# Performance work log

Measured on AMD Instinct MI355X. Metric: run time of the kernel, lower is better.

The kernel has to match this reference:

```python
import jax, jax.numpy as jnp
from jax import lax

D_MODEL = 4096
BATCH = 4
SEQ = 4096
DEPTH = 2
DEC_BATCH = 16
DEC_SEQ = 32
PAST_LEN = 2048

CHUNK = 64
MIX_DIM = D_MODEL
RWKV_HEAD = 64
RWKV_DIM = D_MODEL // 4
RWKV_HEADS = RWKV_DIM // RWKV_HEAD
RWKV_LORA = 64
RWKV_SHIFT_DIM = 3 * RWKV_DIM + 2 * RWKV_LORA
RWKV_GN_EPS = 64e-5
MLA_HEADS = 16
MLA_NOPE = 128
MLA_ROPE = 64
MLA_VHEAD = 128
MLA_DIM = MLA_HEADS * MLA_VHEAD
Q_LORA = D_MODEL // 4
KV_LORA = 512
ROPE_BASE = 10000.0
Q_BLOCK = 128
CONV_DIM = MIX_DIM - RWKV_DIM - MLA_DIM
CONV_W = 3
NORM_EPS = 1e-6
IN_COLS = (RWKV_SHIFT_DIM + RWKV_DIM + Q_LORA + KV_LORA + MLA_ROPE + MLA_DIM
           + 4 * CONV_DIM)


def rms_norm(x, g, eps=NORM_EPS):
    xf = x.astype(jnp.float32)
    y = xf * lax.rsqrt(jnp.mean(xf * xf, axis=-1, keepdims=True) + eps)
    return (y * g.astype(jnp.float32)).astype(x.dtype)


def rotary(x, pos):
    half = MLA_ROPE // 2
    freqs = ROPE_BASE ** (-jnp.arange(half, dtype=jnp.float32) / half)
    ang = pos.astype(jnp.float32)[:, None] * freqs[None, :]
    ang = ang.reshape((ang.shape[0],) + (1,) * (x.ndim - 3) + (half,))
    cos, sin = jnp.cos(ang), jnp.sin(ang)
    xf = x.astype(jnp.float32)
    x1, x2 = xf[..., :half], xf[..., half:]
    return jnp.concatenate([x1 * cos - x2 * sin, x2 * cos + x1 * sin], axis=-1).astype(x.dtype)


def split_columns(p):
    sizes = (RWKV_SHIFT_DIM, RWKV_DIM, Q_LORA, KV_LORA, MLA_ROPE, MLA_DIM,
             CONV_DIM, CONV_DIM, CONV_DIM, CONV_DIM)
    out, start = [], 0
    for s in sizes:
        out.append(p[..., start:start + s])
        start += s
    return out


def block_causal_attention(q_nope, q_rope, k_nope, k_rope, v, q_pos, k_pos):
    scale = (MLA_NOPE + MLA_ROPE) ** -0.5
    k_chunk = k_pos // CHUNK
    q_chunk = q_pos // CHUNK

    def one_block(args):
        qn, qr, qc = args
        s = (jnp.einsum('bqhd,bkhd->bhqk', qn, k_nope).astype(jnp.float32)
             + jnp.einsum('bqhd,bkd->bhqk', qr, k_rope).astype(jnp.float32)) * scale
        visible = k_chunk[None, :] <= qc[:, None]
        s = jnp.where(visible[None, None], s, -1e30)
        p = jax.nn.softmax(s, axis=-1)
        return jnp.einsum('bhqk,bkhd->bqhd', p.astype(v.dtype), v)

    B, T = q_nope.shape[:2]
    if T > Q_BLOCK and T % Q_BLOCK == 0:
        nb = T // Q_BLOCK

        def blocks(t):
            return jnp.moveaxis(t.reshape((B, nb, Q_BLOCK) + t.shape[2:]), 1, 0)

        out = lax.map(one_block, (blocks(q_nope), blocks(q_rope), q_chunk.reshape(nb, Q_BLOCK)))
        return jnp.moveaxis(out, 0, 1).reshape((B, T) + out.shape[3:])
    return one_block((q_nope, q_rope, q_chunk))


def rwkv7_scan(S0, r, w, k, v, kk, a):
    def step(S, inp):
        r_t, w_t, k_t, v_t, kk_t, a_t = inp
        sa = jnp.einsum('bhvk,bhk->bhv', S, -kk_t)
        S = (S * w_t[:, :, None, :] + sa[..., :, None] * (kk_t * a_t)[..., None, :]
             + v_t[..., :, None] * k_t[..., None, :])
        o = jnp.einsum('bhvk,bhk->bhv', S, r_t)
        return S, o

    xs = tuple(jnp.moveaxis(t, 1, 0) for t in (r, w, k, v, kk, a))
    S, o = lax.scan(step, S0, xs)
    return S, jnp.moveaxis(o, 0, 1)


def mixer_layer(x, c, rw_state, rw_shift, conv_buf, lat_past, kr_past,
                w_ada, b_ada, norm_g, w_in, rw_mu, rw_w0, rw_w2, rw_a0, rw_a2,
                rw_kk, rw_ka, rw_rk, rw_ln_g, rw_ln_b, mla_qnorm_g, mla_kvnorm_g,
                mla_w_uq, mla_w_uk, mla_w_uv, mla_qn_nope, mla_qn_rope,
                mla_kn_nope, mla_kn_rope, conv_w, conv_b, w_out):
    B, T, _ = x.shape
    P = lat_past.shape[1]
    f32 = jnp.float32
    q_pos = jnp.arange(P, P + T, dtype=jnp.int32)
    k_pos = jnp.arange(P + T, dtype=jnp.int32)

    mod = c @ w_ada + b_ada
    shift, scale, gate = jnp.split(mod, 3, axis=-1)
    h = rms_norm(x, norm_g) * (1 + scale[:, None]) + shift[:, None]
    proj = h @ w_in
    (rw_pre, rw_gate, cq, ckv, kr_raw, mla_gate,
     cv_b, cv_c, cv_x, cv_gate) = split_columns(proj)

    prev = jnp.concatenate([rw_shift[:, None].astype(rw_pre.dtype), rw_pre[:, :-1]], axis=1)
    xs = rw_pre + (prev - rw_pre) * rw_mu
    r = xs[..., :RWKV_DIM]
    k = xs[..., RWKV_DIM:2 * RWKV_DIM]
    v = xs[..., 2 * RWKV_DIM:3 * RWKV_DIM]
    wl = xs[..., 3 * RWKV_DIM:3 * RWKV_DIM + RWKV_LORA]
    al = xs[..., 3 * RWKV_DIM + RWKV_LORA:]
    w_log = -jax.nn.softplus(-(rw_w0 + jnp.tanh(wl) @ rw_w2).astype(f32)) - 0.5
    decay = jnp.exp(-jnp.exp(w_log))
    a = jax.nn.sigmoid((rw_a0 + al @ rw_a2).astype(f32))

    def heads(t):
        return t.astype(f32).reshape(B, T, RWKV_HEADS, RWKV_HEAD)

    kk = heads(k.astype(f32) * rw_kk.astype(f32))
    kk = kk * lax.rsqrt(jnp.sum(kk * kk, axis=-1, keepdims=True) + 1e-12)
    k_mod = k.astype(f32) * (1 + (a - 1) * rw_ka.astype(f32))
    rh, kh, vh, ah, dh = heads(r), heads(k_mod), heads(v), heads(a), heads(decay)
    new_rw_state, o = rwkv7_scan(rw_state.astype(f32), rh, dh, kh, vh, kk, ah)
    mu = jnp.mean(o, axis=-1, keepdims=True)
    var = jnp.mean(jnp.square(o - mu), axis=-1, keepdims=True)
    o = ((o - mu) * lax.rsqrt(var + RWKV_GN_EPS)).reshape(B, T, RWKV_DIM)
    o = o * rw_ln_g.astype(f32) + rw_ln_b.astype(f32)
    bonus = jnp.sum(rh * kh * rw_rk.astype(f32), axis=-1, keepdims=True) * vh
    rw_out = (o + bonus.reshape(B, T, RWKV_DIM)).astype(x.dtype) * jax.nn.silu(rw_gate)

    q = (rms_norm(cq, mla_qnorm_g) @ mla_w_uq).reshape(B, T, MLA_HEADS, MLA_NOPE + MLA_ROPE)
    q_nope = rms_norm(q[..., :MLA_NOPE], mla_qn_nope)
    q_rope = rotary(rms_norm(q[..., MLA_NOPE:], mla_qn_rope), q_pos)
    lat_new = rms_norm(ckv, mla_kvnorm_g)
    kr_new = rotary(rms_norm(kr_raw, mla_kn_rope), q_pos)
    lat_all = jnp.concatenate([lat_past.astype(lat_new.dtype), lat_new], axis=1)
    kr_all = jnp.concatenate([kr_past.astype(kr_new.dtype), kr_new], axis=1)
    k_nope = rms_norm((lat_all @ mla_w_uk).reshape(B, P + T, MLA_HEADS, MLA_NOPE), mla_kn_nope)
    v_mla = (lat_all @ mla_w_uv).reshape(B, P + T, MLA_HEADS, MLA_VHEAD)
    attn = block_causal_attention(q_nope, q_rope, k_nope, kr_all, v_mla, q_pos, k_pos)
    mla_out = attn.reshape(B, T, MLA_DIM) * jax.nn.silu(mla_gate)

    u = cv_c * cv_x
    up = jnp.concatenate([conv_buf.astype(u.dtype), u], axis=1)
    y = conv_b + up[:, 0:T] * conv_w[0]
    for j in range(1, CONV_W):
        y = y + up[:, j:j + T] * conv_w[j]
    cv_out = cv_b * y * jax.nn.silu(cv_gate)
    new_conv = up[:, T:]

    mix = jnp.concatenate([rw_out, mla_out, cv_out], axis=-1) @ w_out
    x_out = x + gate[:, None] * mix
    return x_out, lat_new, kr_new, new_rw_state.astype(x.dtype), rw_pre[:, -1], new_conv


def setup_inputs(seed: int = 0) -> dict:
    key = jax.random.key(seed)
    ks = iter(jax.random.split(key, 48))

    def nrm(shape, s):
        return s * jax.random.normal(next(ks), shape, jnp.float32)

    D = D_MODEL
    return {
        "x_prompt": nrm((BATCH, SEQ, D), 1.0),
        "x_sample": nrm((DEC_BATCH, DEC_SEQ, D), 1.0),
        "c_prompt": nrm((BATCH, D), 1.0),
        "c_sample": nrm((DEC_BATCH, D), 1.0),
        "cache_mla_latent": nrm((DEPTH, DEC_BATCH, PAST_LEN, KV_LORA), 1.0),
        "cache_mla_krope": nrm((DEPTH, DEC_BATCH, PAST_LEN, MLA_ROPE), 1.0),
        "state_rwkv": nrm((DEPTH, DEC_BATCH, RWKV_HEADS, RWKV_HEAD, RWKV_HEAD), 0.3),
        "state_rwkv_shift": nrm((DEPTH, DEC_BATCH, RWKV_SHIFT_DIM), 1.0),
        "state_conv": nrm((DEPTH, DEC_BATCH, CONV_W - 1, CONV_DIM), 1.0),
        "w_ada": nrm((DEPTH, D, 3 * D), 0.3 * D ** -0.5),
        "b_ada": nrm((DEPTH, 3 * D), 0.02),
        "norm_g": 1.0 + nrm((DEPTH, D), 0.02),
        "w_in": nrm((DEPTH, D, IN_COLS), D ** -0.5),
        "rw_mu": jax.random.uniform(next(ks), (DEPTH, RWKV_SHIFT_DIM), jnp.float32),
        "rw_w0": nrm((DEPTH, RWKV_DIM), 0.5),
        "rw_w2": nrm((DEPTH, RWKV_LORA, RWKV_DIM), 0.5 * RWKV_LORA ** -0.5),
        "rw_a0": nrm((DEPTH, RWKV_DIM), 0.5),
        "rw_a2": nrm((DEPTH, RWKV_LORA, RWKV_DIM), 0.5 * RWKV_LORA ** -0.5),
        "rw_kk": 0.85 + nrm((DEPTH, RWKV_DIM), 0.02),
        "rw_ka": 1.0 + nrm((DEPTH, RWKV_DIM), 0.02),
        "rw_rk": nrm((DEPTH, RWKV_HEADS, RWKV_HEAD), 0.1),
        "rw_ln_g": 1.0 + nrm((DEPTH, RWKV_DIM), 0.02),
        "rw_ln_b": nrm((DEPTH, RWKV_DIM), 0.02),
        "mla_qnorm_g": 1.0 + nrm((DEPTH, Q_LORA), 0.02),
        "mla_kvnorm_g": 1.0 + nrm((DEPTH, KV_LORA), 0.02),
        "mla_w_uq": nrm((DEPTH, Q_LORA, MLA_HEADS * (MLA_NOPE + MLA_ROPE)), Q_LORA ** -0.5),
        "mla_w_uk": nrm((DEPTH, KV_LORA, MLA_HEADS * MLA_NOPE), KV_LORA ** -0.5),
        "mla_w_uv": nrm((DEPTH, KV_LORA, MLA_HEADS * MLA_VHEAD), KV_LORA ** -0.5),
        "mla_qn_nope": 1.0 + nrm((DEPTH, MLA_NOPE), 0.02),
        "mla_qn_rope": 1.0 + nrm((DEPTH, MLA_ROPE), 0.02),
        "mla_kn_nope": 1.0 + nrm((DEPTH, MLA_NOPE), 0.02),
        "mla_kn_rope": 1.0 + nrm((DEPTH, MLA_ROPE), 0.02),
        "conv_w": nrm((DEPTH, CONV_W, CONV_DIM), CONV_W ** -0.5),
        "conv_b": nrm((DEPTH, CONV_DIM), 0.02),
        "w_out": nrm((DEPTH, MIX_DIM, D), MIX_DIM ** -0.5),
    }


def reference(x_prompt, x_sample, c_prompt, c_sample, cache_mla_latent, cache_mla_krope,
              state_rwkv, state_rwkv_shift, state_conv, w_ada, b_ada, norm_g, w_in,
              rw_mu, rw_w0, rw_w2, rw_a0, rw_a2, rw_kk, rw_ka, rw_rk, rw_ln_g, rw_ln_b,
              mla_qnorm_g, mla_kvnorm_g, mla_w_uq, mla_w_uk, mla_w_uv, mla_qn_nope,
              mla_qn_rope, mla_kn_nope, mla_kn_rope, conv_w, conv_b, w_out):
    yp, ys = x_prompt, x_sample
    Bp = x_prompt.shape[0]
    dt = x_prompt.dtype
    lat_p, kr_p, rw_p, sh_p, cv_p = [], [], [], [], []
    lat_s, kr_s, rw_s, sh_s, cv_s = [], [], [], [], []
    for l in range(DEPTH):
        lp = dict(w_ada=w_ada[l], b_ada=b_ada[l], norm_g=norm_g[l], w_in=w_in[l],
# ... rest of the reference not shown
```

## Files before the change

### kernel.hip

```cpp
#include <hip/hip_runtime.h>
#include <cstdio>
#include <cstdint>

#ifndef MK_N_LAUNCHES
#define MK_N_LAUNCHES 1
#endif

#ifndef PROBE_DUP
#define PROBE_DUP -1
#endif
#define REPS(k) ((PROBE_DUP) == (k) ? 2 : 1)
#ifndef ATT_PROBE
#define ATT_PROBE 0
#endif
#ifndef EN_MASK
#define EN_MASK 0xFFFF
#endif
#define EN(k) (((EN_MASK) >> (k)) & 1)
#define GAS __attribute__((address_space(1)))
#define LAS __attribute__((address_space(3)))
typedef unsigned short bf16_t;
typedef short bf16x8 __attribute__((ext_vector_type(8)));
typedef short s16x4 __attribute__((ext_vector_type(4)));
typedef float f32x2 __attribute__((ext_vector_type(2)));
// ... 176 lines not shown
                    a += __shfl_xor(a, 16); a += __shfl_xor(a, 32);
                    ss[ai][m][bj] = a; }
        PG8_LAS float* mine = xl + (wr * 4 + wc) * 256;
        if (fq == 0) {
#pragma unroll
            for (int ai = 0; ai < 2; ++ai)
#pragma unroll
                for (int m = 0; m < 4; ++m)
#pragma unroll
                    for (int bj = 0; bj < 2; ++bj) mine[((ai * 4 + m) * 2 + bj) * 16 + fr] = ss[ai][m][bj];
        }
        asm volatile("s_waitcnt lgkmcnt(0)" ::: "memory"); __builtin_amdgcn_s_barrier(); asm volatile("" ::: "memory");
        const int colh = wc * 32 + 8 * fq;
        const f32x4 g0 = *(const f32x4*)(g + colh), g1 = *(const f32x4*)(g + colh + 4);
        const int head0 = colt >> 7;
        bf16_t* base = Kn + colh;
#pragma unroll
        for (int ai = 0; ai < 2; ++ai)
#pragma unroll
            for (int m = 0; m < 4; ++m) { const size_t r = (size_t)(row0 + ai * HALF + m * 16);
#pragma unroll
                for (int bj = 0; bj < 2; ++bj) {
                    const int slot = ((ai * 4 + m) * 2 + bj) * 16 + fr;
                    const float tot = (xl[(wr * 4 + 0) * 256 + slot] + xl[(wr * 4 + 1) * 256 + slot]) + (xl[(wr * 4 + 2) * 256 + slot] + xl[(wr * 4 + 3) * 256 + slot]);
                    const float rs = rsqrtf(tot * (1.f / 128) + NORM_EPS);
                    const f32x4 v0 = acc[ai][bj][m][0] * rs * g0, v1 = acc[ai][bj][m][1] * rs * g1;
                    u32x4 w; w.x = cvtpk(v0[0], v0[1]); w.y = cvtpk(v0[2], v0[3]); w.z = cvtpk(v1[0], v1[1]); w.w = cvtpk(v1[2], v1[3]);
                    *(u32x4*)(base + ((size_t)(head0 + bj) * KROWS + r) * 128) = w; } }
    }
};
struct EpiPart {
    static constexpr bool PERM = false, AFTER_DRAIN = false;
    float* P;
    __device__ __forceinline__ void operator()(const f32x4 (&acc)[2][2][4][2], const Unit&, int wr, int wc, int fr, int fq) const {
        const int col0 = wc * 32 + 4 * fq;
#pragma unroll
        for (int ai = 0; ai < 2; ++ai)
#pragma unroll
            for (int m = 0; m < 4; ++m) { float* prow = P + (size_t)(ai * HALF + wr * 64 + m * 16 + fr) * BM + col0;
#pragma unroll
                for (int bj = 0; bj < 2; ++bj)
#pragma unroll
                    for (int n = 0; n < 2; ++n) *(f32x4*)(prow + bj * HALF + n * 16) = acc[ai][bj][m][n]; }
    }
};
struct EpiResGate {
    static constexpr bool PERM = false, AFTER_DRAIN = false;
    const float* xp; const float* xs; float* out; const float* gate;
    __device__ __forceinline__ void operator()(const f32x4 (&acc)[2][2][4][2], const Unit& u, int wr, int wc, int fr, int fq) const {
        const int col0 = u.pn * BM + wc * 32 + 4 * fq;
#pragma unroll
        for (int ai = 0; ai < 2; ++ai)
#pragma unroll
            for (int m = 0; m < 4; ++m) {
                const int r = u.pm * BM + ai * HALF + wr * 64 + m * 16 + fr;
                const int seq = r < MP ? (r >> 12) : 4 + ((r - MP) >> 5);
                const float* xr = r < MP ? xp + (size_t)r * DM : xs + (size_t)(r - MP) * DM;
                const float* gr = gate + (size_t)seq * (3 * DM);
                float* orow = out + (size_t)r * DM;
                f32x4 xv4[4], gv4[4];
#pragma unroll
                for (int q = 0; q < 4; ++q) { const int c = col0 + (q >> 1) * HALF + (q & 1) * 16; xv4[q] = *(const f32x4*)(xr + c); gv4[q] = *(const f32x4*)(gr + c); }
#pragma unroll
                for (int q = 0; q < 4; ++q) { const int c = col0 + (q >> 1) * HALF + (q & 1) * 16; *(f32x4*)(orow + c) = xv4[q] + gv4[q] * acc[ai][q >> 1][m][q & 1]; }
            }
    }
};

template <class Epi, class Sched, bool ALIGN_EPI = false, bool SP2 = false>
__device__ __forceinline__ void gemm_phase(PG8_LAS unsigned char* lds, const Gemm g, const Sched& S, const Epi& E) {
    int tid_ = threadIdx.x; asm volatile("" : "+v"(tid_));
    const int tid = tid_, wid = __builtin_amdgcn_readfirstlane(tid >> 6), lane = tid & 63, wr = wid >> 2, wc = wid & 3, fr = lane & 15, fq = lane >> 4;
    const int K = g.K, LD = g.ld ? g.ld : g.K, nt = K / BK;
    unsigned voffA[2], voffB[2];
#pragma unroll
    for (int i = 0; i < 2; ++i) { int R, C; stage_rc(tid * 16 + i * 8192, R, C); const int Rb = Epi::PERM ? ((R & ~31) + perm32(R & 31)) : R;
        voffA[i] = (unsigned)(R * LD + C) * 2u; voffB[i] = (unsigned)(Rb * LD + C) * 2u; }
    const size_t kstep = (size_t)(BK * 2);
    const size_t hstep = (size_t)HALF * LD * 2;
    const size_t tstep = 2 * hstep;
    const unsigned ldsw = (unsigned)wid * 1024u;
    const int aoff = lds_byte(wr * 64 + fr, fq * 8), boff = lds_byte(wc * 32 + fr, fq * 8);
#define PG8_SA(b, h) (((b) * 2 + (h)) * HTB)
#define PG8_SB(b, h) ((4 + (b) * 2 + (h)) * HTB)
#define PG8_STAGE(bufoff, gbase, voff) do { _Pragma("unroll") for (int _i = 0; _i < 2; ++_i) \
        __builtin_amdgcn_global_load_lds((const unsigned*)((const char*)(gbase) + (voff)[_i]), (PG8_LAS unsigned*)(lds + (bufoff) + ldsw + _i * 8192), 16, 0, 0); } while (0)
#define PG8_LDA(dst, b, h) do { _Pragma("unroll") for (int m = 0; m < 4; ++m) _Pragma("unroll") for (int k = 0; k < 2; ++k) dst[m][k] = *(const PG8_LAS bf16x8*)(lds + PG8_SA(b, h) + aoff + m * 2048 + k * 1024); } while (0)
#define PG8_LDB(dst, b, h) do { _Pragma("unroll") for (int n = 0; n < 2; ++n) _Pragma("unroll") for (int k = 0; k < 2; ++k) dst[n][k] = *(const PG8_LAS bf16x8*)(lds + PG8_SB(b, h) + boff + n * 2048 + k * 1024); } while (0)
#define PG8_MMA(ai, bj, At, Bt) do { __builtin_amdgcn_s_setprio(1); _Pragma("unroll") for (int m = 0; m < 4; ++m) _Pragma("unroll") for (int n = 0; n < 2; ++n) _Pragma("unroll") for (int k = 0; k < 2; ++k) \
        acc[ai][bj][m][n] = __builtin_amdgcn_mfma_f32_16x16x32_bf16(Bt[n][k], At[m][k], acc[ai][bj][m][n], 0, 0, 0); __builtin_amdgcn_s_setprio(0); } while (0)
#define PG8_WAIT_V(n) asm volatile("s_waitcnt vmcnt(" #n ")" ::: "memory")
#define PG8_WAIT_L(n) asm volatile("s_waitcnt lgkmcnt(" #n ")" ::: "memory")
#define PG8_BAR __builtin_amdgcn_s_barrier()
#define PG8_SCHED __builtin_amdgcn_sched_barrier(0)
    Unit cur, nxt; int ui = 0;
    if (!S.next(0, cur)) return;
    f32x4 acc[2][2][4][2];
#pragma unroll
    for (int a = 0; a < 2; ++a)
#pragma unroll
        for (int b = 0; b < 2; ++b)
#pragma unroll
            for (int m = 0; m < 4; ++m)
#pragma unroll
                for (int n = 0; n < 2; ++n) acc[a][b][m][n] = (f32x4){0.f, 0.f, 0.f, 0.f};
    bf16x8 At[4][2], B0[2][2], B1[2][2];
    const char* cA = (const char*)g.A + (size_t)cur.pm * tstep; const char* cB = (const char*)g.Bt + (size_t)cur.pn * tstep;
    S.a_ready(cur);
    if constexpr (SP2) {
        PG8_STAGE(PG8_SB(0, 0), cB, voffB); PG8_STAGE(PG8_SB(0, 1), cB + hstep, voffB); PG8_STAGE(PG8_SA(0, 0), cA, voffA); PG8_STAGE(PG8_SA(0, 1), cA + hstep, voffA);
        if (wr == 1) PG8_BAR;
        PG8_WAIT_V(2); PG8_BAR;
        PG8_STAGE(PG8_SB(1, 0), cB + kstep, voffB); PG8_STAGE(PG8_SA(1, 0), cA + kstep, voffA); PG8_STAGE(PG8_SB(1, 1), cB + hstep + kstep, voffB);
        PG8_WAIT_V(6); PG8_BAR;
    } else {
        PG8_STAGE(PG8_SB(0, 0), cB, voffB); PG8_STAGE(PG8_SA(0, 0), cA, voffA); PG8_STAGE(PG8_SB(0, 1), cB + hstep, voffB); PG8_STAGE(PG8_SA(0, 1), cA + hstep, voffA);
        if (wr == 1) PG8_BAR;
// ... 520 lines not shown
        for (int c = 0; c < nch; c += 2) {
            asm volatile("s_waitcnt lgkmcnt(0)" ::: "memory");
            RAWBAR();
            lds_ops(B, lds + slot * SLOT_B, vt, lane); slot = (slot == RING_SLOTS - 1) ? 0 : slot + 1;
            step(Z, A, ocol + (size_t)(16 * c) * RW, fq);
            asm volatile("s_waitcnt lgkmcnt(0)" ::: "memory");
            RAWBAR();
            lds_ops(A, lds + slot * SLOT_B, vt, lane); slot = (slot == RING_SLOTS - 1) ? 0 : slot + 1;
            step(Z, B, ocol + (size_t)(16 * (c + 1)) * RW, fq);
        }
#pragma unroll
        for (int mt = 0; mt < 4; ++mt) *(f32x4*)(s_out + (16 * vt + fr) * 64 + 16 * mt + 4 * fq) = Z[mt];
        asm volatile("s_waitcnt lgkmcnt(0)" : "+v"(A.ga[0][0]), "+v"(A.ra[0]) :: "memory");
        RAWBAR();
    }
#undef RAWBAR
}
#undef CHK_LW
}

constexpr int RING_BYTES = 131072;
constexpr int LDSCTL_OFF = RING_BYTES, MISC_OFF = LDSCTL_OFF + 320, XL_OFF = LDSCTL_OFF + 1024;
constexpr int LDS_BYTES = 147456;
static_assert(att::LDS_BYTES <= RING_BYTES && pg8::STAGE_BYTES <= RING_BYTES && XL_OFF + 8192 <= LDS_BYTES, "LDS map");
constexpr int NWAVES = 8, NPHASE = 16;

struct Args { const float* in[35]; float* out; unsigned char* ws; int ph_lo, ph_hi, li, pad; };

__device__ __forceinline__ void transpose_item(const float* W, int K, int N, bf16_t* WT, int row_off, LAS float* scr, int item, int lane) {
    const int nblk = N / 32, kb = item / nblk, nb = item % nblk, k0 = 64 * kb, n0 = 32 * nb;
    float tv[32];
    const float* wsrc = W + (size_t)(k0 + (lane >> 5)) * N + n0 + (lane & 31);
#pragma unroll
    for (int i = 0; i < 32; ++i) tv[i] = wsrc[(size_t)(2 * i) * N];
#pragma unroll
    for (int i = 0; i < 32; ++i) scr[(2 * i + (lane >> 5)) * 33 + (lane & 31)] = tv[i];
    asm volatile("s_waitcnt lgkmcnt(0)" ::: "memory");
    const int c = lane & 7;
#pragma unroll
    for (int j = 0; j < 4; ++j) { const int n = (lane >> 3) + 8 * j; const LAS float* s = scr + (8 * c) * 33 + n;
        u32x4 o; o.x = cvtpk(s[0 * 33], s[1 * 33]); o.y = cvtpk(s[2 * 33], s[3 * 33]); o.z = cvtpk(s[4 * 33], s[5 * 33]); o.w = cvtpk(s[6 * 33], s[7 * 33]);
        *(u32x4*)(WT + (size_t)(row_off + n0 + n) * K + k0 + 8 * c) = o; }
    asm volatile("s_waitcnt lgkmcnt(0)" ::: "memory");
}
__device__ __forceinline__ void convert_weights(const Args& a, int l, LAS unsigned char* lds, int gw, int ngw, int wave, int lane, int which, unsigned* ticket) {
    unsigned char* ws = a.ws;
    bf16_t* wtin = (bf16_t*)(ws + WS_WTIN); bf16_t* wtout = (bf16_t*)(ws + WS_WTOUT); bf16_t* wtuq = (bf16_t*)(ws + WS_WTUQ); bf16_t* wtukv = (bf16_t*)(ws + WS_WTUKV);
    const float* w_in = a.in[12] + (size_t)l * DM * IN_COLS; const float* w_out = a.in[34] + (size_t)l * DM * DM;
    const float* w_uq = a.in[25] + (size_t)l * QL * QW; const float* w_uk = a.in[26] + (size_t)l * KVL * MLAD; const float* w_uv = a.in[27] + (size_t)l * KVL * MLAD;
    LAS float* scr = (LAS float*)(lds + wave * 16384);
    constexpr int I_IN = (DM / 64) * (IN_COLS / 32), I_OUT = (DM / 64) * (DM / 32), I_UQ = (QL / 64) * (QW / 32), I_UK = (KVL / 64) * (MLAD / 32);
    const int n_in = (which & 1) ? I_IN : 0, n_out = (which & 2) ? I_OUT : 0, n_uq = (which & 4) ? I_UQ : 0, n_uk = (which & 4) ? I_UK : 0;
    const int NITEMS = n_in + n_out + n_uq + 2 * n_uk;
    int it = gw, left = 0;
    for (;; ) {
        if (ticket) {
            if (left == 0) { unsigned tk = 0; if (lane == 0) tk = __hip_atomic_fetch_add(ticket, 8u, __ATOMIC_RELAXED, __HIP_MEMORY_SCOPE_AGENT); it = (int)__builtin_amdgcn_readfirstlane(tk); left = 8; }
            else ++it;
            --left;
        }
        if (it >= NITEMS) break;
        int r = it;
        if (!ticket) it += ngw;
        if (r < n_in) { transpose_item(w_in, DM, IN_COLS, wtin, 0, scr, r, lane); continue; } r -= n_in;
        if (r < n_out) { transpose_item(w_out, DM, DM, wtout, 0, scr, r, lane); continue; } r -= n_out;
        if (r < n_uq) { transpose_item(w_uq, QL, QW, wtuq, 0, scr, r, lane); continue; } r -= n_uq;
        if (r < n_uk) { transpose_item(w_uk, KVL, MLAD, wtukv, 0, scr, r, lane); continue; } r -= n_uk;
        transpose_item(w_uv, KVL, MLAD, wtukv, MLAD, scr, r, lane);
    }
    if (which & 1) { unsigned zz; asm volatile("v_mov_b32 %0, 0" : "=v"(zz));
        for (int p = gw * 64 + lane; p < 64 * DM / 8; p += ngw * 64) *(u32x4*)(wtin + (size_t)IN_COLS * DM + (size_t)p * 8) = (u32x4){zz, zz, zz, zz}; }
}

#define PHASE_LOCALS \
    int t__ = threadIdx.x; asm volatile("" : "+v"(t__)); \
    unsigned long long z__ = 0; asm volatile("" : "+s"(z__)); \
    unsigned char* ws = args.ws + z__; float* out = args.out + z__; \
    int g__ = (int)gridDim.x, b__ = (int)blockIdx.x; asm volatile("" : "+s"(g__), "+s"(b__)); const int G = g__, bx = b__;     \
    const int tid = t__, lane = tid & 63, wave = __builtin_amdgcn_readfirstlane(tid >> 6); \
    const int gw = bx * NWAVES + wave, ngw = G * NWAVES; \
    float2* tab = (float2*)(ws + WS_TAB); float* modp = (float*)(ws + WS_MODP); float* modf = (float*)(ws + WS_MODF); float* rkdot = (float*)(ws + WS_RKDOT); \
    bf16_t* wtin = (bf16_t*)(ws + WS_WTIN); bf16_t* wtout = (bf16_t*)(ws + WS_WTOUT); bf16_t* wtuq = (bf16_t*)(ws + WS_WTUQ); bf16_t* wtukv = (bf16_t*)(ws + WS_WTUKV); \
    bf16_t* hmix = (bf16_t*)(ws + WS_HMIX); bf16_t* proj = (bf16_t*)(ws + WS_PROJ); bf16_t* Kn = (bf16_t*)(ws + WS_KN); bf16_t* Vb = (bf16_t*)(ws + WS_V); \
    char* scanrec = (char*)(ws + WS_SCAN); bf16_t* Qb = (bf16_t*)(ws + WS_Q); bf16_t* latall = (bf16_t*)(ws + WS_LAT); bf16_t* Krb = (bf16_t*)(ws + WS_KR); \
    float* obuf = (float*)(ws + WS_OBUF); bf16_t* qin = (bf16_t*)(ws + WS_QIN); \
    const float* xp = l == 0 ? args.in[0] : out + O_YP; const float* xs = l == 0 ? args.in[1] : out + O_YS; \
    const float* modf_l = modf + (size_t)l * 20 * 3 * DM; \
    (void)tid; (void)lane; (void)wave; (void)gw; (void)ngw; (void)tab; (void)modp; (void)modf; (void)rkdot; (void)wtin; (void)wtout; (void)wtuq; (void)wtukv; (void)hmix; (void)proj; (void)Kn; (void)Vb; \
    (void)scanrec; (void)Qb; (void)latall; (void)Krb; (void)obuf; (void)qin; (void)xp; (void)xs; (void)modf_l;
__global__ void __launch_bounds__(NWAVES * 64, 2) mk_fwd(Args args) {
    extern __shared__ __attribute__((aligned(16))) unsigned char lds_raw[];
    LAS unsigned char* lds = (LAS unsigned char*)lds_raw;
    volatile LAS unsigned* MISC = (volatile LAS unsigned*)(lds + MISC_OFF);
    const int G = gridDim.x, bx = blockIdx.x;
    unsigned* ctl = (unsigned*)(args.ws + WS_CTL);
    for (int u = threadIdx.x; u < (LDS_BYTES - LDSCTL_OFF) / 4; u += NWAVES * 64) ((LAS unsigned*)(lds + LDSCTL_OFF))[u] = 0u;
    __syncthreads();
    XcdBarrier bar = xcd_barrier_post(ctl + CW_BAR + args.li * XCD_BAR_WORDS, MISC + 8);
    const int lo = args.ph_lo, hi = args.ph_hi;
#define IN(k) (lo <= (k) && (k) < hi)
#define SEAM(k) do { if (IN(k) && IN((k) + 1)) xcd_barrier(bar); } while (0)

    if (IN(0) && EN(0)) {
        const int l = 0; PHASE_LOCALS
        for (int i = bx * 512 + tid; i < 4096 * 32; i += G * 512) {
            const int pos = i >> 5, fi = i & 31;
            const float ang = (float)pos * ROPE_FREQ[fi];
            double rev = (double)ang * 0.15915494309189535; rev -= __builtin_rint(rev);
            const float fr = (float)rev;
            tab[i] = make_float2(__builtin_amdgcn_cosf(fr), __builtin_amdgcn_sinf(fr));
        }
        {
            LAS float* cs = (LAS float*)lds;
            for (int w0 = bx; w0 < 256; w0 += G) {
                const int p = w0 % 24, sl = w0 / 24, np = p < 16 ? 11 : 10;
                const int lm = p / 12, cg = p % 12, col = cg * 1024 + tid * 2;
                f32x2 acc[20];
#pragma unroll
                for (int r2 = 0; r2 < 20; ++r2) acc[r2] = (f32x2){0.f, 0.f};
                for (int ch = sl; ch < 32; ch += np) {
                    const int k0 = ch * 128;
// ... 125 lines not shown
                        const bf16_t* pp = proj + (size_t)(m0 + tok - 1) * NPAD + c0; pur[tok] = *(const unsigned*)pp; puk[tok] = *(const unsigned*)(pp + RW); puv[tok] = *(const unsigned*)(pp + 2 * RW); }
                    float lw[16][2], la[16][2];
#pragma unroll
                    for (int t = 0; t < 16; ++t) { lw[t][0] = 0.f; lw[t][1] = 0.f; la[t][0] = 0.f; la[t][1] = 0.f; }
                    u32x2 wvn = *(const u32x2*)(w2pl + c0), avn = *(const u32x2*)(w2pl + (size_t)32 * RW + c0);
                    for (int ip = 0; ip < 32; ++ip) {
                        const u32x2 wv = wvn, av = avn;
                        { const int ipn = ip < 31 ? ip + 1 : 31; wvn = *(const u32x2*)(w2pl + (size_t)ipn * RW + c0); avn = *(const u32x2*)(w2pl + (size_t)(32 + ipn) * RW + c0); }
#pragma unroll
                        for (int tq = 0; tq < 4; ++tq) { const u32x4 x4 = *(LAS const u32x4*)(actP + ip * 16 + tq * 4), y4 = *(LAS const u32x4*)(actP + (32 + ip) * 16 + tq * 4);
#pragma unroll
                            for (int e = 0; e < 4; ++e) { lw[tq * 4 + e][0] = DOT2(x4[e], wv.x, lw[tq * 4 + e][0]); lw[tq * 4 + e][1] = DOT2(x4[e], wv.y, lw[tq * 4 + e][1]);
                                                          la[tq * 4 + e][0] = DOT2(y4[e], av.x, la[tq * 4 + e][0]); la[tq * 4 + e][1] = DOT2(y4[e], av.y, la[tq * 4 + e][1]); } }
                    }
                    float pr[2], pk[2], pv[2];
                    if (first) { if (smp) { pr[0] = shst[c0]; pr[1] = shst[c0 + 1]; pk[0] = shst[RW + c0]; pk[1] = shst[RW + c0 + 1]; pv[0] = shst[2 * RW + c0]; pv[1] = shst[2 * RW + c0 + 1]; }
                                 else { pr[0] = pr[1] = pk[0] = pk[1] = pv[0] = pv[1] = 0.f; } }
                    else { const unsigned ur = pur[0], uk = puk[0], uv = puv[0];
                           pr[0] = bflo(ur); pr[1] = bfhi(ur); pk[0] = bflo(uk); pk[1] = bfhi(uk); pv[0] = bflo(uv); pv[1] = bfhi(uv); }
#pragma unroll
                    for (int tok = 0; tok < 16; ++tok) {
                        const int m = m0 + tok;
                        const unsigned ur = pur[tok + 1], uk = puk[tok + 1], uv = puv[tok + 1];
                        const float cr[2] = {bflo(ur), bfhi(ur)}, ck[2] = {bflo(uk), bfhi(uk)}, cv[2] = {bflo(uv), bfhi(uv)};
                        float rr[2], kk[2], vv[2], dec[2], aa[2], kkn[2], km[2], bb[2];
                        rr[0] = cr[0] + (pr[0] - cr[0]) * mu_r.x; rr[1] = cr[1] + (pr[1] - cr[1]) * mu_r.y;
                        kk[0] = ck[0] + (pk[0] - ck[0]) * mu_k.x; kk[1] = ck[1] + (pk[1] - ck[1]) * mu_k.y;
                        vv[0] = cv[0] + (pv[0] - cv[0]) * mu_v.x; vv[1] = cv[1] + (pv[1] - cv[1]) * mu_v.y;
                        dec[0] = __expf(-0.6065306597126334f * sigmoidf_(w0v.x + lw[tok][0])); dec[1] = __expf(-0.6065306597126334f * sigmoidf_(w0v.y + lw[tok][1]));
                        aa[0] = sigmoidf_(a0v.x + la[tok][0]); aa[1] = sigmoidf_(a0v.y + la[tok][1]);
                        kkn[0] = kk[0] * kkw.x; kkn[1] = kk[1] * kkw.y;
                        const float ssq = sum32(kkn[0] * kkn[0] + kkn[1] * kkn[1]);
                        const float inv = rsqrtf(ssq + 1e-12f);
                        kkn[0] *= inv; kkn[1] *= inv;
                        km[0] = kk[0] * (1.f + (aa[0] - 1.f) * kaw.x); km[1] = kk[1] * (1.f + (aa[1] - 1.f) * kaw.y);
                        bb[0] = kkn[0] * aa[0]; bb[1] = kkn[1] * aa[1];
                        const float rkd = sum32(rr[0] * km[0] * rkw.x + rr[1] * km[1] * rkw.y);
                        if (kp == 0) rkdot[(size_t)m * 16 + h] = rkd;
                        char* rec = scanrec + (rec0 + tok) * REC;
                        *(f32x2*)(rec + kp * 8) = (f32x2){dec[0], dec[1]};
                        *(f32x2*)(rec + 256 + kp * 8) = (f32x2){kkn[0], kkn[1]};
                        *(f32x2*)(rec + 512 + kp * 8) = (f32x2){bb[0], bb[1]};
                        *(unsigned*)(rec + 768 + kp * 4) = cvtpk(rr[0], rr[1]);
                        *(unsigned*)(rec + 896 + kp * 4) = cvtpk(km[0], km[1]);
                        *(unsigned*)(rec + 1024 + kp * 4) = cvtpk(vv[0], vv[1]);
                        pr[0] = cr[0]; pr[1] = cr[1]; pk[0] = ck[0]; pk[1] = ck[1]; pv[0] = cv[0]; pv[1] = cv[1];
                    }
                }
                __syncthreads();
            }
            {
                const float* gq = args.in[23] + (size_t)l * QL; const float* gkv = args.in[24] + (size_t)l * KVL; const float* gkr = args.in[31] + (size_t)l * ROPE;
                const float* cw = args.in[32] + (size_t)l * 3 * CONVD; const float* cb = args.in[33] + (size_t)l * CONVD;
                f32x4 gq4[4]; gq4[0] = *(const f32x4*)(gq + lane * 8); gq4[1] = *(const f32x4*)(gq + lane * 8 + 4); gq4[2] = *(const f32x4*)(gq + 512 + lane * 8); gq4[3] = *(const f32x4*)(gq + 512 + lane * 8 + 4);
                const f32x4 gkv0 = *(const f32x4*)(gkv + lane * 8), gkv1 = *(const f32x4*)(gkv + lane * 8 + 4); const float gkr1 = gkr[lane];
                for (int m = gw; m < M; m += ngw) {
                    const bool smp = m >= MP;
                    const int b = smp ? ((m - MP) >> 5) : (m >> 12), t = smp ? ((m - MP) & 31) : (m & 4095);
                    const int pos = smp ? PAST + t : t;
                    const int T = smp ? DS : SEQ;
                    const size_t lrow = smp ? (size_t)MP + (size_t)b * SKEYS + PAST + t : (size_t)m;
                    float* lat_out = smp ? out + O_LATS + ((size_t)(l * DB + b) * DS + t) * KVL : out + O_LATP + ((size_t)(l * NB + b) * SEQ + t) * KVL;
                    float* kr_out = smp ? out + O_KRS + ((size_t)(l * DB + b) * DS + t) * ROPE : out + O_KRP + ((size_t)(l * NB + b) * SEQ + t) * ROPE;
                    const bf16_t* prow = proj + (size_t)m * NPAD;
                    const u32x4 rq0 = *(const u32x4*)(prow + C_CQ + lane * 8), rq1 = *(const u32x4*)(prow + C_CQ + 512 + lane * 8), rkv = *(const u32x4*)(prow + C_CKV + lane * 8);
                    const bf16_t rkr = prow[C_KR + lane];
                    u32x4 rgt[6];
#pragma unroll
                    for (int j = 0; j < 6; ++j) { const int c = j * 512 + lane * 8; rgt[j] = *(const u32x4*)(prow + (c < RW ? C_RWGATE + c : C_MGATE + (c - RW))); }
                    const bf16_t* prow1 = t >= 1 ? prow - NPAD : prow; const bf16_t* prow2 = t >= 2 ? prow - 2 * NPAD : prow;
                    u32x4 rcc[2][3], rcx[2][3], rvb[2], rvg[2];
#pragma unroll
                    for (int j = 0; j < 2; ++j) { const int c = j * 512 + lane * 8;
                        rcc[j][0] = *(const u32x4*)(prow + C_CVC + c); rcx[j][0] = *(const u32x4*)(prow + C_CVX + c);
                        rcc[j][1] = *(const u32x4*)(prow1 + C_CVC + c); rcx[j][1] = *(const u32x4*)(prow1 + C_CVX + c);
                        rcc[j][2] = *(const u32x4*)(prow2 + C_CVC + c); rcx[j][2] = *(const u32x4*)(prow2 + C_CVX + c);
                        rvb[j] = *(const u32x4*)(prow + C_CVB + c); rvg[j] = *(const u32x4*)(prow + C_CVG + c); }
                    const float2 cs = tab[pos * 32 + (lane & 31)];
                    f32x4 cbw[2][8];
#pragma unroll
                    for (int j = 0; j < 2; ++j) { const int c = j * 512 + lane * 8;
#pragma unroll
                        for (int hh = 0; hh < 2; ++hh) { cbw[j][hh] = *(const f32x4*)(cb + c + 4 * hh); cbw[j][2 + hh] = *(const f32x4*)(cw + c + 4 * hh);
                            cbw[j][4 + hh] = *(const f32x4*)(cw + CONVD + c + 4 * hh); cbw[j][6 + hh] = *(const f32x4*)(cw + 2 * CONVD + c + 4 * hh); } }
                    {
                        float f[16]; unpack8(rq0, f); unpack8(rq1, f + 8);
                        float ss = 0.f;
#pragma unroll
                        for (int e = 0; e < 16; ++e) ss += f[e] * f[e];
                        const float rstd = rsqrtf(wave_sum(ss) * (1.f / QL) + NORM_EPS);
#pragma unroll
                        for (int j = 0; j < 2; ++j) { const f32x4 g0 = gq4[2 * j], g1 = gq4[2 * j + 1];
                            float y[8];
#pragma unroll
                            for (int e = 0; e < 4; ++e) { y[e] = f[j * 8 + e] * rstd * g0[e]; y[4 + e] = f[j * 8 + 4 + e] * rstd * g1[e]; }
                            *(u32x4*)(qin + (size_t)m * QL + j * 512 + lane * 8) = pack8(y); }
                    }
                    {
                        float f[8]; unpack8(rkv, f);
                        float ss = 0.f;
#pragma unroll
                        for (int e = 0; e < 8; ++e) ss += f[e] * f[e];
                        const float rstd = rsqrtf(wave_sum(ss) * (1.f / KVL) + NORM_EPS);
                        const f32x4 g0 = gkv0, g1 = gkv1;
                        float y[8];
#pragma unroll
                        for (int e = 0; e < 4; ++e) { y[e] = f[e] * rstd * g0[e]; y[4 + e] = f[4 + e] * rstd * g1[e]; }
                        *(f32x4*)(lat_out + lane * 8) = (f32x4){y[0], y[1], y[2], y[3]}; *(f32x4*)(lat_out + lane * 8 + 4) = (f32x4){y[4], y[5], y[6], y[7]};
                        *(u32x4*)(latall + lrow * KVL + lane * 8) = pack8(y);
                    }
                    {
                        const float x = bf2f(rkr);
                        const float rstd = rsqrtf(wave_sum(x * x) * (1.f / ROPE) + NORM_EPS);
                        const float y = x * rstd * gkr1;
                        const float pt = __shfl_xor(y, 32);
                        const float o = lane < 32 ? y * cs.x - pt * cs.y : y * cs.x + pt * cs.y;
                        kr_out[lane] = o; Krb[lrow * ROPE + lane] = f2bf(o);
                    }
                    {
                        const float* cbuf = args.in[8] + (size_t)(l * DB + b) * 2 * CONVD;
                        float* cv_out = smp ? out + O_CVS + (size_t)(l * DB + b) * 2 * CONVD : out + O_CVP + (size_t)(l * NB + b) * 2 * CONVD;
#pragma unroll
                        for (int j = 0; j < 2; ++j) {
                            const int c = j * 512 + lane * 8;
                            float u0[8], u1[8], u2[8], fa[8], fb[8];
                            unpack8(rcc[j][0], fa); unpack8(rcx[j][0], fb);
#pragma unroll
                            for (int e = 0; e < 8; ++e) u0[e] = fa[e] * fb[e];
                            if (t >= 1) { unpack8(rcc[j][1], fa); unpack8(rcx[j][1], fb);
#pragma unroll
                                for (int e = 0; e < 8; ++e) u1[e] = fa[e] * fb[e]; }
                            else {
#pragma unroll
                                for (int e = 0; e < 8; ++e) u1[e] = smp ? cbuf[CONVD + c + e] : 0.f; }
                            if (t >= 2) { unpack8(rcc[j][2], fa); unpack8(rcx[j][2], fb);
#pragma unroll
                                for (int e = 0; e < 8; ++e) u2[e] = fa[e] * fb[e]; }
                            else {
#pragma unroll
                                for (int e = 0; e < 8; ++e) u2[e] = smp ? cbuf[t * CONVD + c + e] : 0.f; }
                            float vb[8], vg[8], y[8];
                            unpack8(rvb[j], vb); unpack8(rvg[j], vg);
#pragma unroll
                            for (int e = 0; e < 8; ++e) { const float yy = cbw[j][e >> 2][e & 3] + u2[e] * cbw[j][2 + (e >> 2)][e & 3] + u1[e] * cbw[j][4 + (e >> 2)][e & 3] + u0[e] * cbw[j][6 + (e >> 2)][e & 3];
                                y[e] = vb[e] * yy * siluf_(vg[e]); }
                            *(u32x4*)(hmix + (size_t)m * DM + 3072 + c) = pack8(y);
                            if (t >= T - 2) { float* co = cv_out + (size_t)(t - (T - 2)) * CONVD + c;
                                *(f32x4*)co = (f32x4){u0[0], u0[1], u0[2], u0[3]}; *(f32x4*)(co + 4) = (f32x4){u0[4], u0[5], u0[6], u0[7]}; }
                        }
                    }
#pragma unroll
                    for (int j = 0; j < 6; ++j) {
                        const int c = j * 512 + lane * 8;
                        float f[8]; unpack8(rgt[j], f);
#pragma unroll
                        for (int e = 0; e < 8; ++e) f[e] = siluf_(f[e]);
                        *(u32x4*)(hmix + (size_t)m * DM + c) = pack8(f);
                    }
                }
            }
            {
                const float* clat = args.in[4] + (size_t)l * DB * PAST * KVL; const float* ckr = args.in[5] + (size_t)l * DB * PAST * ROPE;
                if (G == 256) {
                    for (int r0 = gw; r0 < DB * PAST; r0 += 4 * 2048) {
                        f32x4 a0[4], a1[4]; float kx[4];
#pragma unroll
                        for (int q = 0; q < 4; ++q) { const int r = r0 + q * 2048;
                            a0[q] = *(const f32x4*)(clat + (size_t)r * KVL + lane * 8); a1[q] = *(const f32x4*)(clat + (size_t)r * KVL + lane * 8 + 4); kx[q] = ckr[(size_t)r * ROPE + lane]; }
#pragma unroll
                        for (int q = 0; q < 4; ++q) { const int r = r0 + q * 2048;
                            const int b = r >> 11, p = r & 2047; const size_t lrow = (size_t)MP + (size_t)b * SKEYS + p;
                            u32x4 w; w.x = cvtpk(a0[q].x, a0[q].y); w.y = cvtpk(a0[q].z, a0[q].w); w.z = cvtpk(a1[q].x, a1[q].y); w.w = cvtpk(a1[q].z, a1[q].w);
                            *(u32x4*)(latall + lrow * KVL + lane * 8) = w;
                            Krb[lrow * ROPE + lane] = f2bf(kx[q]); }
                    }
                } else {
                    for (int r = gw; r < DB * PAST; r += ngw) {
                        const int b = r >> 11, p = r & 2047; const size_t lrow = (size_t)MP + (size_t)b * SKEYS + p;
                        const f32x4 a0 = *(const f32x4*)(clat + (size_t)r * KVL + lane * 8), a1 = *(const f32x4*)(clat + (size_t)r * KVL + lane * 8 + 4);
                        u32x4 w; w.x = cvtpk(a0.x, a0.y); w.y = cvtpk(a0.z, a0.w); w.z = cvtpk(a1.x, a1.y); w.w = cvtpk(a1.z, a1.w);
                        *(u32x4*)(latall + lrow * KVL + lane * 8) = w;
                        Krb[lrow * ROPE + lane] = f2bf(ckr[(size_t)r * ROPE + lane]);
                    }
                }
            }
            for (int i = bx * 512 + tid; i < 20 * SHIFT_DIM; i += G * 512) {
                const int seq = i / SHIFT_DIM, col = i % SHIFT_DIM;
                const int mlast = seq < 4 ? seq * SEQ + SEQ - 1 : MP + (seq - 4) * DS + DS - 1;
                float* dst = seq < 4 ? out + O_SHP + (size_t)(l * NB + seq) * SHIFT_DIM : out + O_SHS + (size_t)(l * DB + (seq - 4)) * SHIFT_DIM;
                dst[col] = bf2f(proj[(size_t)mlast * NPAD + col]);
            }
        }
        SEAM(pb + 2);
        if (IN(pb + 3) && EN(5)) {
            {
                PHASE_LOCALS
                char* chkb = (char*)(ws + WS_CHK);
// ... 165 lines not shown
```

Measured before the change: 7.196 ms.

## Software-pipeline weight transpose loads and batch epilogue loads, drop hoisted norm weights

The static-schedule path of the weight conversion now prefetches the next tile's 32 loads into registers before transposing the current tile through LDS, which overlaps global load latency with LDS work. The residual-gate GEMM epilogue now issues loads for two m-rows (16 vectors) before storing, which raises memory-level parallelism. In the per-row norm/conv stage, the gamma and conv weights are no longer held in registers across the loop but are reloaded each row. This lowers register pressure at the cost of extra cached loads, while the prefetching raises register use in the other two paths.

```diff
diff --git a/kernel.hip b/kernel.hip
--- a/kernel.hip
+++ b/kernel.hip
@@ -252,17 +252,16 @@
 #pragma unroll
         for (int ai = 0; ai < 2; ++ai)
 #pragma unroll
-            for (int m = 0; m < 4; ++m) {
-                const int r = u.pm * BM + ai * HALF + wr * 64 + m * 16 + fr;
-                const int seq = r < MP ? (r >> 12) : 4 + ((r - MP) >> 5);
-                const float* xr = r < MP ? xp + (size_t)r * DM : xs + (size_t)(r - MP) * DM;
-                const float* gr = gate + (size_t)seq * (3 * DM);
-                float* orow = out + (size_t)r * DM;
-                f32x4 xv4[4], gv4[4];
-#pragma unroll
-                for (int q = 0; q < 4; ++q) { const int c = col0 + (q >> 1) * HALF + (q & 1) * 16; xv4[q] = *(const f32x4*)(xr + c); gv4[q] = *(const f32x4*)(gr + c); }
-#pragma unroll
-                for (int q = 0; q < 4; ++q) { const int c = col0 + (q >> 1) * HALF + (q & 1) * 16; *(f32x4*)(orow + c) = xv4[q] + gv4[q] * acc[ai][q >> 1][m][q & 1]; }
+            for (int mp = 0; mp < 2; ++mp) {
+                f32x4 xv8[8], gv8[8];
+#pragma unroll
+                for (int q = 0; q < 8; ++q) { const int m = 2 * mp + (q >> 2), r = u.pm * BM + ai * HALF + wr * 64 + m * 16 + fr, c = col0 + ((q >> 1) & 1) * HALF + (q & 1) * 16;
+                    const int seq = r < MP ? (r >> 12) : 4 + ((r - MP) >> 5);
+                    const float* xr = r < MP ? xp + (size_t)r * DM : xs + (size_t)(r - MP) * DM;
+                    xv8[q] = *(const f32x4*)(xr + c); gv8[q] = *(const f32x4*)(gate + (size_t)seq * (3 * DM) + c); }
+#pragma unroll
+                for (int q = 0; q < 8; ++q) { const int m = 2 * mp + (q >> 2), r = u.pm * BM + ai * HALF + wr * 64 + m * 16 + fr, c = col0 + ((q >> 1) & 1) * HALF + (q & 1) * 16;
+                    *(f32x4*)(out + (size_t)r * DM + c) = xv8[q] + gv8[q] * acc[ai][(q >> 1) & 1][m][q & 1]; }
             }
     }
 };
@@ -889,6 +888,45 @@
     constexpr int I_IN = (DM / 64) * (IN_COLS / 32), I_OUT = (DM / 64) * (DM / 32), I_UQ = (QL / 64) * (QW / 32), I_UK = (KVL / 64) * (MLAD / 32);
     const int n_in = (which & 1) ? I_IN : 0, n_out = (which & 2) ? I_OUT : 0, n_uq = (which & 4) ? I_UQ : 0, n_uk = (which & 4) ? I_UK : 0;
     const int NITEMS = n_in + n_out + n_uq + 2 * n_uk;
+    if (!ticket) {
+#define CW_DECODE(it_, W_, K_, N_, WT_, off_, r_) do { int r0_ = (it_); W_ = w_in; K_ = DM; N_ = IN_COLS; WT_ = wtin; off_ = 0; \
+            if (r0_ >= n_in) { r0_ -= n_in; W_ = w_out; K_ = DM; N_ = DM; WT_ = wtout; \
+                if (r0_ >= n_out) { r0_ -= n_out; W_ = w_uq; K_ = QL; N_ = QW; WT_ = wtuq; \
+                    if (r0_ >= n_uq) { r0_ -= n_uq; W_ = w_uk; K_ = KVL; N_ = MLAD; WT_ = wtukv; \
+                        if (r0_ >= n_uk) { r0_ -= n_uk; W_ = w_uv; off_ = MLAD; } } } } r_ = r0_; } while (0)
+#define CW_LOAD(tv_, W_, N_, r_) do { const int nblk_ = (N_) / 32, k0_ = 64 * ((r_) / nblk_), n0_ = 32 * ((r_) % nblk_); \
+            const float* wsrc_ = (W_) + (size_t)(k0_ + (lane >> 5)) * (N_) + n0_ + (lane & 31); \
+            _Pragma("unroll") for (int i = 0; i < 32; ++i) tv_[i] = wsrc_[(size_t)(2 * i) * (N_)]; } while (0)
+        if (gw < NITEMS) {
+            const float* Wc; bf16_t* WTc; int Kc, Nc, offc, rc;
+            float tv[32];
+            CW_DECODE(gw, Wc, Kc, Nc, WTc, offc, rc); CW_LOAD(tv, Wc, Nc, rc);
+#pragma unroll 1
+            for (int it = gw; it < NITEMS; it += ngw) {
+                const int itn = it + ngw < NITEMS ? it + ngw : NITEMS - 1;
+                const float* Wn; bf16_t* WTn; int Kn_, Nn, offn, rn;
+                float tn[32];
+                CW_DECODE(itn, Wn, Kn_, Nn, WTn, offn, rn); CW_LOAD(tn, Wn, Nn, rn);
+                {
+                    const int nblk = Nc / 32, k0 = 64 * (rc / nblk), n0 = 32 * (rc % nblk);
+#pragma unroll
+                    for (int i = 0; i < 32; ++i) scr[(2 * i + (lane >> 5)) * 33 + (lane & 31)] = tv[i];
+                    asm volatile("s_waitcnt lgkmcnt(0)" ::: "memory");
+                    const int c = lane & 7;
+#pragma unroll
+                    for (int j = 0; j < 4; ++j) { const int n = (lane >> 3) + 8 * j; const LAS float* sp = scr + (8 * c) * 33 + n;
+                        u32x4 o; o.x = cvtpk(sp[0 * 33], sp[1 * 33]); o.y = cvtpk(sp[2 * 33], sp[3 * 33]); o.z = cvtpk(sp[4 * 33], sp[5 * 33]); o.w = cvtpk(sp[6 * 33], sp[7 * 33]);
+                        *(u32x4*)(WTc + (size_t)(offc + n0 + n) * Kc + k0 + 8 * c) = o; }
+                    asm volatile("s_waitcnt lgkmcnt(0)" ::: "memory");
+                }
+#pragma unroll
+                for (int i = 0; i < 32; ++i) tv[i] = tn[i];
+                Wc = Wn; WTc = WTn; Kc = Kn_; Nc = Nn; offc = offn; rc = rn;
+            }
+        }
+#undef CW_DECODE
+#undef CW_LOAD
+    } else {
     int it = gw, left = 0;
     for (;; ) {
         if (ticket) {
@@ -904,6 +942,7 @@
         if (r < n_uq) { transpose_item(w_uq, QL, QW, wtuq, 0, scr, r, lane); continue; } r -= n_uq;
         if (r < n_uk) { transpose_item(w_uk, KVL, MLAD, wtukv, 0, scr, r, lane); continue; } r -= n_uk;
         transpose_item(w_uv, KVL, MLAD, wtukv, MLAD, scr, r, lane);
+    }
     }
     if (which & 1) { unsigned zz; asm volatile("v_mov_b32 %0, 0" : "=v"(zz));
         for (int p = gw * 64 + lane; p < 64 * DM / 8; p += ngw * 64) *(u32x4*)(wtin + (size_t)IN_COLS * DM + (size_t)p * 8) = (u32x4){zz, zz, zz, zz}; }
@@ -1135,8 +1174,6 @@
             {
                 const float* gq = args.in[23] + (size_t)l * QL; const float* gkv = args.in[24] + (size_t)l * KVL; const float* gkr = args.in[31] + (size_t)l * ROPE;
                 const float* cw = args.in[32] + (size_t)l * 3 * CONVD; const float* cb = args.in[33] + (size_t)l * CONVD;
-                f32x4 gq4[4]; gq4[0] = *(const f32x4*)(gq + lane * 8); gq4[1] = *(const f32x4*)(gq + lane * 8 + 4); gq4[2] = *(const f32x4*)(gq + 512 + lane * 8); gq4[3] = *(const f32x4*)(gq + 512 + lane * 8 + 4);
-                const f32x4 gkv0 = *(const f32x4*)(gkv + lane * 8), gkv1 = *(const f32x4*)(gkv + lane * 8 + 4); const float gkr1 = gkr[lane];
                 for (int m = gw; m < M; m += ngw) {
                     const bool smp = m >= MP;
                     const int b = smp ? ((m - MP) >> 5) : (m >> 12), t = smp ? ((m - MP) & 31) : (m & 4095);
@@ -1160,12 +1197,6 @@
                         rcc[j][2] = *(const u32x4*)(prow2 + C_CVC + c); rcx[j][2] = *(const u32x4*)(prow2 + C_CVX + c);
                         rvb[j] = *(const u32x4*)(prow + C_CVB + c); rvg[j] = *(const u32x4*)(prow + C_CVG + c); }
                     const float2 cs = tab[pos * 32 + (lane & 31)];
-                    f32x4 cbw[2][8];
-#pragma unroll
-                    for (int j = 0; j < 2; ++j) { const int c = j * 512 + lane * 8;
-#pragma unroll
-                        for (int hh = 0; hh < 2; ++hh) { cbw[j][hh] = *(const f32x4*)(cb + c + 4 * hh); cbw[j][2 + hh] = *(const f32x4*)(cw + c + 4 * hh);
-                            cbw[j][4 + hh] = *(const f32x4*)(cw + CONVD + c + 4 * hh); cbw[j][6 + hh] = *(const f32x4*)(cw + 2 * CONVD + c + 4 * hh); } }
                     {
                         float f[16]; unpack8(rq0, f); unpack8(rq1, f + 8);
                         float ss = 0.f;
@@ -1173,7 +1204,7 @@
                         for (int e = 0; e < 16; ++e) ss += f[e] * f[e];
                         const float rstd = rsqrtf(wave_sum(ss) * (1.f / QL) + NORM_EPS);
 #pragma unroll
-                        for (int j = 0; j < 2; ++j) { const f32x4 g0 = gq4[2 * j], g1 = gq4[2 * j + 1];
+                        for (int j = 0; j < 2; ++j) { const f32x4 g0 = *(const f32x4*)(gq + j * 512 + lane * 8), g1 = *(const f32x4*)(gq + j * 512 + lane * 8 + 4);
                             float y[8];
 #pragma unroll
                             for (int e = 0; e < 4; ++e) { y[e] = f[j * 8 + e] * rstd * g0[e]; y[4 + e] = f[j * 8 + 4 + e] * rstd * g1[e]; }
@@ -1185,7 +1216,7 @@
 #pragma unroll
                         for (int e = 0; e < 8; ++e) ss += f[e] * f[e];
                         const float rstd = rsqrtf(wave_sum(ss) * (1.f / KVL) + NORM_EPS);
-                        const f32x4 g0 = gkv0, g1 = gkv1;
+                        const f32x4 g0 = *(const f32x4*)(gkv + lane * 8), g1 = *(const f32x4*)(gkv + lane * 8 + 4);
                         float y[8];
 #pragma unroll
                         for (int e = 0; e < 4; ++e) { y[e] = f[e] * rstd * g0[e]; y[4 + e] = f[4 + e] * rstd * g1[e]; }
@@ -1195,7 +1226,7 @@
                     {
                         const float x = bf2f(rkr);
                         const float rstd = rsqrtf(wave_sum(x * x) * (1.f / ROPE) + NORM_EPS);
-                        const float y = x * rstd * gkr1;
+                        const float y = x * rstd * gkr[lane];
                         const float pt = __shfl_xor(y, 32);
                         const float o = lane < 32 ? y * cs.x - pt * cs.y : y * cs.x + pt * cs.y;
                         kr_out[lane] = o; Krb[lrow * ROPE + lane] = f2bf(o);
@@ -1225,7 +1256,7 @@
                             float vb[8], vg[8], y[8];
                             unpack8(rvb[j], vb); unpack8(rvg[j], vg);
 #pragma unroll
-                            for (int e = 0; e < 8; ++e) { const float yy = cbw[j][e >> 2][e & 3] + u2[e] * cbw[j][2 + (e >> 2)][e & 3] + u1[e] * cbw[j][4 + (e >> 2)][e & 3] + u0[e] * cbw[j][6 + (e >> 2)][e & 3];
+                            for (int e = 0; e < 8; ++e) { const float yy = cb[c + e] + u2[e] * cw[c + e] + u1[e] * cw[CONVD + c + e] + u0[e] * cw[2 * CONVD + c + e];
                                 y[e] = vb[e] * yy * siluf_(vg[e]); }
                             *(u32x4*)(hmix + (size_t)m * DM + 3072 + c) = pack8(y);
                             if (t >= T - 2) { float* co = cv_out + (size_t)(t - (T - 2)) * CONVD + c;
```

After: 7.141 ms, median of 2. Within noise of the previous version (-0.8%).
